# Kernel tuning notes

Measured on AMD Instinct MI355X. Metric: run time of the kernel, lower is better.

## Reference

```python
import jax, jax.numpy as jnp
from jax import lax

D_MODEL = 1024
BATCH = 16
SEQ = 256
DEPTH = 1
DEC_BATCH = 8
DEC_SEQ = 2048
PAST_LEN = 512

GRID_W = 64
EPS = 1e-6
MLA_HEADS = 8
MLA_NOPE = 64
MLA_ROPE = 32
MLA_V = 64
Q_LORA = 256
KV_LORA = 128
ROPE_BASE = 10000.0
ATTN_BLOCK = 128
RET_HEADS = 4
RET_DK = 128
RET_DV = 128
RET_CHUNK = 64
MIX_A = MLA_HEADS * MLA_V
MIX_B = RET_HEADS * RET_DV
IN_SIZES = (Q_LORA, KV_LORA, MLA_ROPE, RET_HEADS * RET_DK, RET_HEADS * RET_DK, MIX_B, MIX_B, D_MODEL, D_MODEL)
D_IN = Q_LORA + KV_LORA + MLA_ROPE + 2 * RET_HEADS * RET_DK + 2 * MIX_B + 2 * D_MODEL
PEER_HEADS = 8
PEER_DQ = 256
N_KEYS = 128
N_EXPERTS = N_KEYS * N_KEYS
PEER_TOPK = 16
PEER_BLOCK = 128


def _split(a, sizes):
    out = []
    start = 0
    for s in sizes:
        out.append(a[..., start:start + s])
        start += s
    return out


def _rmsnorm(x, g):
    xf = x.astype(jnp.float32)
    xf = xf * lax.rsqrt(jnp.mean(xf * xf, axis=-1, keepdims=True) + EPS)
    return xf.astype(x.dtype) * g


def _modulate(h, shift, scale):
    return h * (1 + scale) + shift


def _rope_2d(x):
    T = x.shape[1]
    rows = T // GRID_W
    row = jnp.repeat(jnp.arange(rows, dtype=jnp.float32), GRID_W)
    col = jnp.tile(jnp.arange(GRID_W, dtype=jnp.float32), rows)
    nf = MLA_ROPE // 4
    freqs = jnp.power(ROPE_BASE, -jnp.arange(nf, dtype=jnp.float32) / nf)
    ang = jnp.concatenate([row[:, None] * freqs, col[:, None] * freqs], axis=-1)
    ang = ang.reshape((T,) + (1,) * (x.ndim - 3) + (MLA_ROPE // 2,))
    cos = jnp.cos(ang).astype(x.dtype)
    sin = jnp.sin(ang).astype(x.dtype)
    x1, x2 = x[..., :MLA_ROPE // 2], x[..., MLA_ROPE // 2:]
    return jnp.concatenate([x1 * cos - x2 * sin, x1 * sin + x2 * cos], axis=-1)


def _project(h, w_in, q_norm, kv_norm, w_uq):
    B, T, _ = h.shape
    cq, ckv, kr, rq, rk, rv, rg, ga, gb = _split(h @ w_in, IN_SIZES)
    q = (_rmsnorm(cq, q_norm) @ w_uq).reshape(B, T, MLA_HEADS, MLA_NOPE + MLA_ROPE)
    qn, qr = q[..., :MLA_NOPE], q[..., MLA_NOPE:]
    ckv = _rmsnorm(ckv, kv_norm)
    rq = rq.reshape(B, T, RET_HEADS, RET_DK)
    rk = rk.reshape(B, T, RET_HEADS, RET_DK) * (RET_DK ** -0.5)
    rv = rv.reshape(B, T, RET_HEADS, RET_DV)
    return qn, qr, ckv, kr, rq, rk, rv, rg, ga, gb


def _expand_kv(ckv, w_ukv):
    B, T, _ = ckv.shape
    kv = (ckv @ w_ukv).reshape(B, T, MLA_HEADS, MLA_NOPE + MLA_V)
    return kv[..., :MLA_NOPE], kv[..., MLA_NOPE:]


def _mla_attend(q_nope, q_rope, k_nope, k_rope, v):
    B, Tq, H, _ = q_nope.shape
    nb = Tq // ATTN_BLOCK
    scale = (MLA_NOPE + MLA_ROPE) ** -0.5

    def block(qs):
        qn, qr = qs
        s = jnp.einsum('bqhd,bkhd->bhqk', qn, k_nope) + jnp.einsum('bqhr,bkr->bhqk', qr, k_rope)
        p = jax.nn.softmax(s.astype(jnp.float32) * scale, axis=-1).astype(v.dtype)
        return jnp.einsum('bhqk,bkhd->bqhd', p, v)

    qb = lambda a: jnp.moveaxis(a.reshape(B, nb, ATTN_BLOCK, H, a.shape[-1]), 1, 0)
    out = lax.map(block, (qb(q_nope), qb(q_rope)))
    return jnp.moveaxis(out, 0, 1).reshape(B, Tq, H * MLA_V)


def _retention_dir(q, k, v, decay_logit, s0):
    B, T, H, dk = q.shape
    dv = v.shape[-1]
    C = RET_CHUNK
    n = T // C
    lg = jax.nn.log_sigmoid(decay_logit.astype(jnp.float32))[:, None]
    idx = jnp.arange(C, dtype=jnp.float32)
    diff = idx[:, None] - idx[None, :]
    dmat = jnp.where(diff >= 0, jnp.exp(lg[:, :, None] * jnp.maximum(diff, 0.0)), 0.0)
    q_dec = jnp.exp(lg * (idx + 1.0)).T
    k_dec = jnp.exp(lg * (C - 1.0 - idx)).T
    c_dec = jnp.exp(lg[:, 0] * C)
    chunks = lambda a: jnp.moveaxis(a.astype(jnp.float32).reshape(B, n, C, H, a.shape[-1]), 1, 0)

    def step(S, inp):
        qc, kc, vc = inp
        sc = jnp.einsum('bihd,bjhd->bhij', qc, kc) * dmat
        intra = jnp.einsum('bhij,bjhe->bihe', sc, vc)
        cross = jnp.einsum('bihd,bhde->bihe', qc * q_dec[None, :, :, None], S)
        S_new = S * c_dec[None, :, None, None] + jnp.einsum('bjhd,bjhe->bhde', kc * k_dec[None, :, :, None], vc)
        return S_new, intra + cross

    S_fin, out = lax.scan(step, s0.astype(jnp.float32), (chunks(q), chunks(k), chunks(v)))
    out = jnp.moveaxis(out, 0, 1).reshape(B, T, H, dv)
    return out, S_fin.astype(s0.dtype)


def _retention(rq, rk, rv, rg, logit_f, logit_b, s0_f, s0_b, gn):
    y_f, s_f = _retention_dir(rq, rk, rv, logit_f, s0_f)
    y_b, s_b = _retention_dir(jnp.flip(rq, 1), jnp.flip(rk, 1), jnp.flip(rv, 1), logit_b, s0_b)
    y = y_f + jnp.flip(y_b, 1)
    mu = jnp.mean(y, axis=-1, keepdims=True)
    var = jnp.mean(jnp.square(y - mu), axis=-1, keepdims=True)
    y = ((y - mu) * lax.rsqrt(var + EPS)).astype(rv.dtype)
    B, T = y.shape[0], y.shape[1]
    y = y.reshape(B, T, MIX_B) * gn
    return jax.nn.silu(rg) * y, s_f, s_b


def _merge(attn, ret, ga, gb, w_up_a, w_up_b, w_o):
    return (jax.nn.sigmoid(ga) * (attn @ w_up_a) + jax.nn.sigmoid(gb) * (ret @ w_up_b)) @ w_o


def _peer(h, wq, keys1, keys2, u_tab, v_tab):
    B, T, D = h.shape
    xb_all = h.reshape(-1, PEER_BLOCK, D)

    def block(xb):
        q = (xb @ wq).reshape(PEER_BLOCK, PEER_HEADS, PEER_DQ)
        q1, q2 = q[..., :PEER_DQ // 2], q[..., PEER_DQ // 2:]
        s1 = jnp.einsum('nhd,hkd->nhk', q1, keys1).astype(jnp.float32)
        s2 = jnp.einsum('nhd,hkd->nhk', q2, keys2).astype(jnp.float32)
        v1, i1 = lax.top_k(s1, PEER_TOPK)
        v2, i2 = lax.top_k(s2, PEER_TOPK)
        cand = (v1[..., :, None] + v2[..., None, :]).reshape(PEER_BLOCK, PEER_HEADS, PEER_TOPK * PEER_TOPK)
        vals, ci = lax.top_k(cand, PEER_TOPK)
        e = jnp.take_along_axis(i1, ci // PEER_TOPK, axis=-1) * N_KEYS + jnp.take_along_axis(i2, ci % PEER_TOPK, axis=-1)
        g = jax.nn.softmax(vals, axis=-1).astype(xb.dtype)
        a = jax.nn.gelu(jnp.einsum('nd,nhkd->nhk', xb, u_tab[e]))
        return jnp.einsum('nhk,nhkd->nd', g * a, v_tab[e])

    return lax.map(block, xb_all).reshape(B, T, D)


def setup_inputs(seed: int = 0) -> dict:
    key = jax.random.key(seed)
    ks = iter(jax.random.split(key, 40))
    nrm = lambda shape, s: s * jax.random.normal(next(ks), shape, jnp.float32)
    ones = lambda shape: 1.0 + nrm(shape, 0.01)
    base_logit = jnp.log(jnp.exp2(5.0 + jnp.arange(RET_HEADS, dtype=jnp.float32)) - 1.0)
    return {
        'x_prompt': nrm((BATCH, SEQ, D_MODEL), 1.0),
        'x_sample': nrm((DEC_BATCH, DEC_SEQ, D_MODEL), 1.0),
        'c': nrm((DEC_BATCH, D_MODEL), 1.0),
        'cache_ckv': nrm((DEC_BATCH, DEPTH, PAST_LEN, KV_LORA), 1.0),
        'cache_krope': nrm((DEC_BATCH, DEPTH, PAST_LEN, MLA_ROPE), 1.0),
        'state_ret_fwd': nrm((DEC_BATCH, DEPTH, RET_HEADS, RET_DK, RET_DV), 0.5),
        'state_ret_bwd': nrm((DEC_BATCH, DEPTH, RET_HEADS, RET_DK, RET_DV), 0.5),
        'c_ctx': nrm((D_MODEL,), 1.0),
        'w_mod': nrm((DEPTH, D_MODEL, 6 * D_MODEL), 0.5 * D_MODEL ** -0.5),
        'b_mod': nrm((DEPTH, 6 * D_MODEL), 0.01),
        'norm_mix': ones((DEPTH, D_MODEL)),
        'norm_ffn': ones((DEPTH, D_MODEL)),
        'norm_final': ones((D_MODEL,)),
        'w_in': nrm((DEPTH, D_MODEL, D_IN), D_MODEL ** -0.5),
        'q_norm': ones((DEPTH, Q_LORA)),
        'kv_norm': ones((DEPTH, KV_LORA)),
        'w_uq': nrm((DEPTH, Q_LORA, MLA_HEADS * (MLA_NOPE + MLA_ROPE)), Q_LORA ** -0.5),
        'w_ukv': nrm((DEPTH, KV_LORA, MLA_HEADS * (MLA_NOPE + MLA_V)), KV_LORA ** -0.5),
        'ret_logit_fwd': base_logit[None, :] + nrm((DEPTH, RET_HEADS), 0.01),
        'ret_logit_bwd': base_logit[None, :] + nrm((DEPTH, RET_HEADS), 0.01),
        'ret_gn': ones((DEPTH, MIX_B)),
        'w_up_a': nrm((DEPTH, MIX_A, D_MODEL), MIX_A ** -0.5),
        'w_up_b': nrm((DEPTH, MIX_B, D_MODEL), MIX_B ** -0.5),
        'w_o': nrm((DEPTH, D_MODEL, D_MODEL), D_MODEL ** -0.5),
        'peer_wq': nrm((DEPTH, D_MODEL, PEER_HEADS * PEER_DQ), D_MODEL ** -0.5),
        'peer_keys1': nrm((DEPTH, PEER_HEADS, N_KEYS, PEER_DQ // 2), (PEER_DQ // 2) ** -0.5),
        'peer_keys2': nrm((DEPTH, PEER_HEADS, N_KEYS, PEER_DQ // 2), (PEER_DQ // 2) ** -0.5),
        'peer_u': nrm((DEPTH, N_EXPERTS, D_MODEL), D_MODEL ** -0.5),
        'peer_v': nrm((DEPTH, N_EXPERTS, D_MODEL), 0.1),
    }


def reference(x_prompt, x_sample, c, cache_ckv, cache_krope, state_ret_fwd, state_ret_bwd, c_ctx,
              w_mod, b_mod, norm_mix, norm_ffn, norm_final, w_in, q_norm, kv_norm, w_uq, w_ukv,
              ret_logit_fwd, ret_logit_bwd, ret_gn, w_up_a, w_up_b, w_o,
              peer_wq, peer_keys1, peer_keys2, peer_u, peer_v):
    xp, xs = x_prompt, x_sample
    new_ckv, new_kr, new_sf, new_sb = [], [], [], []
    for l in range(DEPTH):
        mod_c = jax.nn.silu(c_ctx) @ w_mod[l] + b_mod[l]
        mod_s = (jax.nn.silu(c) @ w_mod[l] + b_mod[l])[:, None, :]
        sh1c, sc1c, g1c, sh2c, sc2c, g2c = _split(mod_c, (D_MODEL,) * 6)
        sh1s, sc1s, g1s, sh2s, sc2s, g2s = _split(mod_s, (D_MODEL,) * 6)

        h = _modulate(_rmsnorm(xp, norm_mix[l]), sh1c, sc1c)
        qn, qr, ckv, kr, rq, rk, rv, rg, ga, gb = _project(h, w_in[l], q_norm[l], kv_norm[l], w_uq[l])
        kn, v = _expand_kv(ckv, w_ukv[l])
        attn = _mla_attend(qn, qr, kn, kr, v)
        zero = jnp.zeros((xp.shape[0], RET_HEADS, RET_DK, RET_DV), xp.dtype)
        ret, sf, sb = _retention(rq, rk, rv, rg, ret_logit_fwd[l], ret_logit_bwd[l], zero, zero, ret_gn[l])
        xp = xp + g1c * _merge(attn, ret, ga, gb, w_up_a[l], w_up_b[l], w_o[l])
        h = _modulate(_rmsnorm(xp, norm_ffn[l]), sh2c, sc2c)
        xp = xp + g2c * _peer(h, peer_wq[l], peer_keys1[l], peer_keys2[l], peer_u[l], peer_v[l])
        new_ckv.append(ckv)
        new_kr.append(kr)
        new_sf.append(sf)
        new_sb.append(sb)

        h = _modulate(_rmsnorm(xs, norm_mix[l]), sh1s, sc1s)
        qn, qr, ckv_s, kr_s, rq, rk, rv, rg, ga, gb = _project(h, w_in[l], q_norm[l], kv_norm[l], w_uq[l])
        qr = _rope_2d(qr)
        kr_s = _rope_2d(kr_s)
        ckv_all = jnp.concatenate([ckv_s, cache_ckv[:, l]], axis=1)
        kr_all = jnp.concatenate([kr_s, cache_krope[:, l]], axis=1)
        kn, v = _expand_kv(ckv_all, w_ukv[l])
        attn = _mla_attend(qn, qr, kn, kr_all, v)
        ret, _, _ = _retention(rq, rk, rv, rg, ret_logit_fwd[l], ret_logit_bwd[l],
# ... rest of the reference not shown
```

## Files before the change

kernel.hip:

```cpp
#include <hip/hip_runtime.h>
#include <hip/hip_cooperative_groups.h>
#include <cstdio>
namespace cg = cooperative_groups;

#define DI __device__ __forceinline__
typedef unsigned short bf16_t;
using bf16x8 = __attribute__((ext_vector_type(8))) short;
using f32x4 = __attribute__((ext_vector_type(4))) float;
using u32x4 = __attribute__((ext_vector_type(4))) unsigned;
using u32x2 = __attribute__((ext_vector_type(2))) unsigned;

#ifndef N_LAUNCH_SPLIT
#define N_LAUNCH_SPLIT 0
#endif

constexpr int NTOK = 20480, NPT = 4096, DM = 1024;
constexpr int NPHASE = 17;
constexpr size_t MiB = 1u << 20;
constexpr size_t OFF_WINT = 0, OFF_WUQT = 9 * MiB, OFF_WUKVT = 9 * MiB + 512 * 1024, OFF_WUPAT = 10 * MiB,
                 OFF_WUPBT = 11 * MiB, OFF_WOT = 12 * MiB, OFF_WCT = 14 * MiB, OFF_WPQB = 18 * MiB,
                 OFF_KEYSB = 22 * MiB, OFF_MOD = 22 * MiB + 512 * 1024, OFF_BAR = 22 * MiB + 768 * 1024, OFF_ROPE = 23 * MiB, A0 = 24 * MiB;
constexpr size_t OFF_PD = A0 + 104 * MiB, OFF_H1 = A0 + 0, OFF_CQ = A0 + 40 * MiB, OFF_CKVRAW = A0 + 50 * MiB, OFF_KRRAW = A0 + 60 * MiB,
                 OFF_RQ = A0 + 63 * MiB, OFF_RK = A0 + 83 * MiB, OFF_KT = A0 + 103 * MiB, OFF_VT = A0 + 123 * MiB,
                 OFF_SRG = A0 + 143 * MiB, OFF_CKVALL = A0 + 163 * MiB, OFF_KRALL = A0 + 169 * MiB,
                 OFF_UF = A0 + 171 * MiB, OFF_UB = A0 + 187 * MiB,
                 OFF_SF = A0 + 0, OFF_SB = A0 + 8 * MiB, OFF_RET = A0 + 16 * MiB,
                 OFF_Q = A0 + 63 * MiB, OFF_KN = A0 + 93 * MiB, OFF_VTA = A0 + 117 * MiB, OFF_ATTN = A0 + 141 * MiB,
                 OFF_M = A0 + 163 * MiB,
                 OFF_H2 = A0 + 56 * MiB, OFF_TABU = A0 + 36 * MiB, OFF_TABV = A0 + 0, OFF_INVU = A0 + 52 * MiB,
                 OFF_INVV = A0 + 53 * MiB, OFF_ELIST = A0 + 16 * MiB, OFF_GLIST = A0 + 26 * MiB, OFF_SCORES = A0 + 104 * MiB;
constexpr size_t OUT_CKV = 20971520, OUT_KR = 21495808, OUT_SF = 21626880, OUT_SB = 22675456;
constexpr int NKV = 24576;
constexpr int SMEM_BYTES = 73728;

struct Params {
  const float *x_prompt, *x_sample, *c, *cache_ckv, *cache_krope, *st_f, *st_b, *c_ctx, *w_mod, *b_mod, *norm_mix,
      *norm_ffn, *norm_final, *w_in, *q_norm, *kv_norm, *w_uq, *w_ukv, *lg_f, *lg_b, *ret_gn, *w_up_a, *w_up_b, *w_o,
      *peer_wq, *keys1, *keys2, *peer_u, *peer_v;
  float* out;
  char* ws;
};

DI unsigned f2bf(float x) {
  unsigned u = __float_as_uint(x);
  u += 0x7fffu + ((u >> 16) & 1u);
  return u >> 16;
}
DI float bf2f(unsigned b) { return __uint_as_float(b << 16); }
typedef __bf16 hbf16x2_t __attribute__((ext_vector_type(2)));
typedef float hf32x2_t __attribute__((ext_vector_type(2)));
DI unsigned pack2(float a, float b) {
  hf32x2_t f = {a, b};
  return __builtin_bit_cast(unsigned, __builtin_convertvector(f, hbf16x2_t));
}
DI float ex2(float x) { return __builtin_amdgcn_exp2f(x); }
DI float bflo(unsigned u) { return __uint_as_float(u << 16); }
DI float bfhi(unsigned u) { return __uint_as_float(u & 0xffff0000u); }
DI float wsum(float v) {
#pragma unroll
  for (int o = 32; o > 0; o >>= 1) v += __shfl_xor(v, o);
  return v;
}
DI float sigmoidf_(float x) { return __builtin_amdgcn_rcpf(1.f + __builtin_amdgcn_exp2f(-1.4426950408889634f * x)); }
DI float siluf_(float x) { return x * __builtin_amdgcn_rcpf(1.f + __builtin_amdgcn_exp2f(-1.4426950408889634f * x)); }
DI float geluf_(float x) { return 0.5f * x * (1.f + tanhf(0.7978845608028654f * (x + 0.044715f * x * x * x))); }
DI const float* xrow(const Params& p, int tok) {
  return tok < NPT ? p.x_prompt + (size_t)tok * DM : p.x_sample + (size_t)(tok - NPT) * DM;
}
DI int modidx(int tok) { return tok < NPT ? 0 : 1 + ((tok - NPT) >> 11); }
DI int kvrow(int tok) {
  if (tok < NPT) return tok;
  int t = tok - NPT;
  return NPT + (t >> 11) * 2560 + (t & 2047);
}
DI void st_bf16x16(bf16_t* dst, const float (&v)[16]) {
  u32x4 a, b;
  a[0] = pack2(v[0], v[1]); a[1] = pack2(v[2], v[3]); a[2] = pack2(v[4], v[5]); a[3] = pack2(v[6], v[7]);
  b[0] = pack2(v[8], v[9]); b[1] = pack2(v[10], v[11]); b[2] = pack2(v[12], v[13]); b[3] = pack2(v[14], v[15]);
  *(u32x4*)dst = a;
  *(u32x4*)(dst + 8) = b;
}
DI void st_f32x16(float* dst, const float (&v)[16]) {
#pragma unroll
  for (int i = 0; i < 4; ++i) *(float4*)(dst + 4 * i) = make_float4(v[4 * i], v[4 * i + 1], v[4 * i + 2], v[4 * i + 3]);
}
DI void ld_bf16x16(const bf16_t* src, float (&v)[16]) {
  u32x4 a = *(const u32x4*)src, b = *(const u32x4*)(src + 8);
#pragma unroll
  for (int i = 0; i < 4; ++i) {
    v[2 * i] = bflo(a[i]); v[2 * i + 1] = bfhi(a[i]);
    v[8 + 2 * i] = bflo(b[i]); v[8 + 2 * i + 1] = bfhi(b[i]);
  }
}

constexpr int LDK = 64;
DI void gemm_issue0(const bf16_t* __restrict__ A, int lda, const bf16_t* __restrict__ B, int ldb, u32x4 (&ra)[4], u32x4 (&rb)[4]) {
  const int tid = threadIdx.x;
#pragma unroll
  for (int i = 0; i < 4; ++i) {
    const int c = tid + 256 * i;
    const int r = c >> 3, k8 = (c & 7) * 8;
    ra[i] = *(const u32x4*)(A + (size_t)r * lda + k8);
    rb[i] = *(const u32x4*)(B + (size_t)r * ldb + k8);
  }
}
template <int SCALE>
DI void gemm_kloop_pre(f32x4 (&acc)[4][4], const bf16_t* __restrict__ A, int lda, const bf16_t* __restrict__ B, int ldb,
                       int K, char* smem, float sc_a, float sc_b, u32x4 (&ra)[4], u32x4 (&rb)[4]) {
  bf16_t* As = (bf16_t*)smem;
  bf16_t* Bs = As + 128 * LDK;
  const int tid = threadIdx.x, lane = tid & 63, w = tid >> 6, wm = w >> 1, wn = w & 1, l15 = lane & 15, g = lane >> 4;
  int arow[4], kc[4], ldsa[4], ldsb[4];
#pragma unroll
  for (int i = 0; i < 4; ++i) {
    int c = tid + 256 * i;
    int r = c >> 3;
    kc[i] = (c & 7) * 8;
    arow[i] = r;
    int rr = r & 63;
    int rho = (r & 64) | (((rr >> 2) & 3) << 4) | ((rr >> 4) << 2) | (rr & 3);
    ldsa[i] = rho * LDK + (((c & 7) ^ ((rho >> 1) & 7)) * 8);
    ldsb[i] = r * LDK + (((c & 7) ^ ((r >> 1) & 7)) * 8);
  }
  __syncthreads();
#pragma unroll
  for (int i = 0; i < 4; ++i) {
    *(u32x4*)(As + ldsa[i]) = ra[i];
    *(u32x4*)(Bs + ldsb[i]) = rb[i];
  }
  if (64 < K) {
#pragma unroll
    for (int i = 0; i < 4; ++i) {
      ra[i] = *(const u32x4*)(A + (size_t)arow[i] * lda + 64 + kc[i]);
      rb[i] = *(const u32x4*)(B + (size_t)arow[i] * ldb + 64 + kc[i]);
    }
  }
  __syncthreads();
  int buf = 0;
  for (int k0 = 0; k0 < K; k0 += 64, buf ^= 1) {
    const bf16_t* Ac = As + buf * (256 * LDK);
    const bf16_t* Bc = Bs + buf * (256 * LDK);
#pragma unroll
    for (int ks = 0; ks < 2; ++ks) {
      bf16x8 af[4], bfr[4];
#pragma unroll
      for (int f = 0; f < 4; ++f)
        af[f] = *(const bf16x8*)(Ac + (wm * 64 + f * 16 + l15) * LDK + (((ks * 4 + g) ^ (l15 >> 1)) * 8));
#pragma unroll
      for (int c = 0; c < 4; ++c)
        bfr[c] = *(const bf16x8*)(Bc + (wn * 64 + c * 16 + l15) * LDK + (((ks * 4 + g) ^ (l15 >> 1)) * 8));
      if (SCALE) {
        float fac[8];
#pragma unroll
        for (int i = 0; i < 8; ++i) fac[i] = ex2(sc_a + sc_b * (float)(k0 + ks * 32 + g * 8 + i));
#pragma unroll
        for (int f = 0; f < 4; ++f) {
          u32x4 u = __builtin_bit_cast(u32x4, af[f]);
#pragma unroll
          for (int i = 0; i < 4; ++i) u[i] = pack2(bflo(u[i]) * fac[2 * i], bfhi(u[i]) * fac[2 * i + 1]);
          af[f] = __builtin_bit_cast(bf16x8, u);
        }
      }
#pragma unroll
      for (int f = 0; f < 4; ++f)
#pragma unroll
        for (int c = 0; c < 4; ++c) acc[f][c] = __builtin_amdgcn_mfma_f32_16x16x32_bf16(af[f], bfr[c], acc[f][c], 0, 0, 0);
    }
    if (k0 + 64 < K) {
      bf16_t* An = As + (buf ^ 1) * (256 * LDK);
      bf16_t* Bn = Bs + (buf ^ 1) * (256 * LDK);
#pragma unroll
      for (int i = 0; i < 4; ++i) {
        *(u32x4*)(An + ldsa[i]) = ra[i];
        *(u32x4*)(Bn + ldsb[i]) = rb[i];
      }
      if (k0 + 128 < K) {
#pragma unroll
        for (int i = 0; i < 4; ++i) {
          ra[i] = *(const u32x4*)(A + (size_t)arow[i] * lda + k0 + 128 + kc[i]);
          rb[i] = *(const u32x4*)(B + (size_t)arow[i] * ldb + k0 + 128 + kc[i]);
        }
      }
      __syncthreads();
    }
  }
}
template <int SCALE>
DI void gemm_kloop(f32x4 (&acc)[4][4], const bf16_t* __restrict__ A, int lda, const bf16_t* __restrict__ B, int ldb,
                   int K, char* smem, float sc_a, float sc_b) {
  u32x4 ra[4], rb[4];
  gemm_issue0(A, lda, B, ldb, ra, rb);
  gemm_kloop_pre<SCALE>(acc, A, lda, B, ldb, K, smem, sc_a, sc_b, ra, rb);
}
DI void acc_zero(f32x4 (&acc)[4][4]) {
#pragma unroll
  for (int f = 0; f < 4; ++f)
#pragma unroll
    for (int c = 0; c < 4; ++c) acc[f][c] = f32x4{0.f, 0.f, 0.f, 0.f};
}
template <class F>
DI void epilogue(const f32x4 (&acc)[4][4], F&& epi) {
  const int tid = threadIdx.x, lane = tid & 63, w = tid >> 6, wm = w >> 1, wn = w & 1, l15 = lane & 15, g = lane >> 4;
#pragma unroll
  for (int c = 0; c < 4; ++c) {
    float v[16];
#pragma unroll
    for (int f = 0; f < 4; ++f)
#pragma unroll
      for (int j = 0; j < 4; ++j) v[f * 4 + j] = acc[f][c][j];
    epi(wm * 64 + 16 * g, wn * 64 + c * 16 + l15, v);
  }
}
DI bool tile_map(int it, int Ft, int Tt, int fsplit, int& ft, int& tt) {
  const int bid = blockIdx.x, nb = gridDim.x;
  int xcd = bid & 7, loc = bid >> 3, nloc = nb >> 3;
  if (loc >= nloc) return false;
  int fg = xcd % fsplit, tg = xcd / fsplit, tsplit = 8 / fsplit;
  int Fg = Ft / fsplit, Tg = Tt / tsplit;
  int i = loc + it * nloc;
  if (i >= Fg * Tg) return false;
  ft = fg * Fg + i % Fg;
  tt = tg * Tg + i / Fg;
  return true;
}
DI int vbid() {
  const int bid = blockIdx.x, nb = gridDim.x;
  if (nb & 7) return bid;
  return (bid & 7) * (nb >> 3) + (bid >> 3);
}

DI int colmap(int mode, int np) {
  if (mode == 1) return np < 416 ? np : (np < 512 ? -1 : np - 96);
  if (mode == 2) return np < 512 ? ((np >> 6) * 128 + (np & 63)) : (((np - 512) >> 6) * 128 + 64 + ((np - 512) & 63));
  return np;
}
DI void tconv_tile(const float* __restrict__ src, int ldsrc, bf16_t* __restrict__ dst, int K, int kt, int nt, int mode,
                   char* smem) {
  float* lds = (float*)smem;
  const int tid = threadIdx.x;
  {
    int col = tid & 63, rq = tid >> 6;
    int n = colmap(mode, nt * 64 + col);
#pragma unroll 4
    for (int r = 0; r < 16; ++r) {
      int kl = r * 4 + rq;
      float v = n >= 0 ? src[(size_t)(kt * 64 + kl) * ldsrc + n] : 0.f;
      lds[kl * 65 + col] = v;
    }
  }
  __syncthreads();
  {
    int nl = tid >> 2, kq = (tid & 3) * 16;
    float v[16];
#pragma unroll
    for (int i = 0; i < 16; ++i) v[i] = lds[(kq + i) * 65 + nl];
    st_bf16x16(dst + (size_t)(nt * 64 + nl) * K + kt * 64 + kq, v);
  }
  __syncthreads();
}
DI void mod_item(const Params& p, int item, char* smem) {
  float* sil = (float*)smem;
  const int tid = threadIdx.x;
  const int cg_ = item >> 2, slab = item & 3, kbase = slab * 256;
  for (int i = tid; i < 9 * 256; i += 256) {
    int j = i >> 8, k = kbase + (i & 255);
    float cv = j == 0 ? p.c_ctx[k] : p.c[(j - 1) * 1024 + k];
    sil[i] = siluf_(cv);
  }
  __syncthreads();
  const int kq = tid >> 6, nn = tid & 63, n0 = cg_ * 64;
  float acc[9];
#pragma unroll
  for (int j = 0; j < 9; ++j) acc[j] = 0.f;
#pragma unroll 1
  for (int i0 = 0; i0 < 64; i0 += 16) {
    float wv[16];
#pragma unroll
    for (int i = 0; i < 16; ++i) wv[i] = p.w_mod[(size_t)(kbase + kq + 4 * (i0 + i)) * 6144 + n0 + nn];
#pragma unroll
    for (int i = 0; i < 16; ++i)
#pragma unroll
      for (int j = 0; j < 9; ++j) acc[j] += sil[j * 256 + kq + 4 * (i0 + i)] * wv[i];
  }
  __syncthreads();
  float* part = (float*)smem + 9 * 256;
#pragma unroll
  for (int j = 0; j < 9; ++j) part[(kq * 9 + j) * 64 + nn] = acc[j];
  __syncthreads();
  float* mod = (float*)(p.ws + OFF_MOD);
  for (int i = tid; i < 9 * 64; i += 256) {
    int j = i >> 6, n = i & 63;
    float s = part[(0 * 9 + j) * 64 + n] + part[(1 * 9 + j) * 64 + n] + part[(2 * 9 + j) * 64 + n] + part[(3 * 9 + j) * 64 + n];
    if (slab == 0) s += p.b_mod[n0 + n];
    atomicAdd(mod + j * 6144 + n0 + n, s);
  }
  __syncthreads();
}
DI void conv_flat(const float* __restrict__ src, bf16_t* __restrict__ dst, size_t n) {
  size_t i = ((size_t)blockIdx.x * 256 + threadIdx.x) * 8;
  const size_t stride = (size_t)gridDim.x * 256 * 8;
  for (; i < n; i += stride) {
    float4 a = *(const float4*)(src + i), b = *(const float4*)(src + i + 4);
    u32x4 o;
    o[0] = pack2(a.x, a.y); o[1] = pack2(a.z, a.w); o[2] = pack2(b.x, b.y); o[3] = pack2(b.z, b.w);
    *(u32x4*)(dst + i) = o;
  }
}
DI void phase0(const Params& p, char* smem) {
  const int bid = blockIdx.x, nb = gridDim.x;
  char* ws = p.ws;
  const int n_mod = 384;
  const int t_in = 16 * 72, t_uq = 4 * 12, t_ukv = 2 * 16, t_upa = 8 * 16, t_upb = 8 * 16, t_o = 16 * 16;
  const int total = n_mod + t_in + t_uq + t_ukv + t_upa + t_upb + t_o;
  for (int it = bid; it < total; it += nb) {
    int i = it;
    if (i < n_mod) { mod_item(p, i, smem); continue; }
    i -= n_mod;
    if (i < t_in) { tconv_tile(p.w_in, 4512, (bf16_t*)(ws + OFF_WINT), 1024, i / 72, i % 72, 1, smem); continue; }
    i -= t_in;
    if (i < t_uq) { tconv_tile(p.w_uq, 768, (bf16_t*)(ws + OFF_WUQT), 256, i / 12, i % 12, 0, smem); continue; }
    i -= t_uq;
    if (i < t_ukv) { tconv_tile(p.w_ukv, 1024, (bf16_t*)(ws + OFF_WUKVT), 128, i / 16, i % 16, 2, smem); continue; }
    i -= t_ukv;
    if (i < t_upa) { tconv_tile(p.w_up_a, 1024, (bf16_t*)(ws + OFF_WUPAT), 512, i / 16, i % 16, 0, smem); continue; }
    i -= t_upa;
    if (i < t_upb) { tconv_tile(p.w_up_b, 1024, (bf16_t*)(ws + OFF_WUPBT), 512, i / 16, i % 16, 0, smem); continue; }
    i -= t_upb;
    tconv_tile(p.w_o, 1024, (bf16_t*)(ws + OFF_WOT), 1024, i / 16, i % 16, 0, smem);
  }
  conv_flat(p.peer_wq, (bf16_t*)(ws + OFF_WPQB), (size_t)1024 * 2048);
  {
    size_t i = ((size_t)bid * 256 + threadIdx.x) * 8;
    const size_t stride = (size_t)nb * 256 * 8;
    bf16_t* kb = (bf16_t*)(ws + OFF_KEYSB);
    for (; i < (size_t)2 * 131072; i += stride) {
      int half = i >= 131072;
      size_t s = i - (size_t)half * 131072;
      int h = (int)(s >> 14);
      size_t r = s & 16383;
      const float* src = (half ? p.keys2 : p.keys1) + s;
      float4 a = *(const float4*)(src), b = *(const float4*)(src + 4);
      u32x4 o;
      o[0] = pack2(a.x, a.y); o[1] = pack2(a.z, a.w); o[2] = pack2(b.x, b.y); o[3] = pack2(b.z, b.w);
      *(u32x4*)(kb + ((size_t)(h * 2 + half) << 14) + r) = o;
    }
  }
  {
    float2* rope = (float2*)(ws + OFF_ROPE);
    for (int idx = bid * 256 + threadIdx.x; idx < 2048 * 16; idx += nb * 256) {
      const int t = idx >> 4, a = idx & 15;
      const float pos = (a < 8) ? (float)(t >> 6) : (float)(t & 63);
      const float fr = exp2f(-(float)(a & 7) * 1.6609640474436813f);
      float sn, cs;
      sincosf(pos * fr, &sn, &cs);
      rope[idx] = make_float2(cs, sn);
    }
  }
}

DI void rows_norm_mod(const Params& p, const float* nw, int sh_off, int sc_off, bool from_out, bf16_t* dst) {
  const int lane = threadIdx.x & 63, w = threadIdx.x >> 6;
  const float* mod = (const float*)(p.ws + OFF_MOD);
  for (int tok = blockIdx.x * 4 + w; tok < NTOK; tok += gridDim.x * 4) {
    const float* xr = from_out ? p.out + (size_t)tok * DM : xrow(p, tok);
    const float* mj = mod + modidx(tok) * 6144;
    float4 xv[4];
    float ss = 0.f;
#pragma unroll
    for (int i = 0; i < 4; ++i) {
      xv[i] = *(const float4*)(xr + (i * 64 + lane) * 4);
      ss += xv[i].x * xv[i].x + xv[i].y * xv[i].y + xv[i].z * xv[i].z + xv[i].w * xv[i].w;
    }
    ss = wsum(ss);
    float rstd = rsqrtf(ss * (1.f / 1024.f) + 1e-6f);
#pragma unroll
    for (int i = 0; i < 4; ++i) {
      int e = (i * 64 + lane) * 4;
      float4 nv = *(const float4*)(nw + e), sh = *(const float4*)(mj + sh_off + e), sc = *(const float4*)(mj + sc_off + e);
      float h0 = (xv[i].x * rstd) * nv.x * (1.f + sc.x) + sh.x;
      float h1 = (xv[i].y * rstd) * nv.y * (1.f + sc.y) + sh.y;
      float h2 = (xv[i].z * rstd) * nv.z * (1.f + sc.z) + sh.z;
      float h3 = (xv[i].w * rstd) * nv.w * (1.f + sc.w) + sh.w;
      u32x2 o;
      o[0] = pack2(h0, h1); o[1] = pack2(h2, h3);
      *(u32x2*)(dst + (size_t)tok * DM + e) = o;
    }
  }
}
DI void phase1(const Params& p, char* smem) {
  rows_norm_mod(p, p.norm_mix, 0, 1024, false, (bf16_t*)(p.ws + OFF_H1));
  const bf16_t* wpq = (const bf16_t*)(p.ws + OFF_WPQB);
  const bf16_t* kb = (const bf16_t*)(p.ws + OFF_KEYSB);
  bf16_t* wct = (bf16_t*)(p.ws + OFF_WCT);
  for (int it = blockIdx.x; it < 128; it += gridDim.x) {
    int hh = it >> 3, mt = it & 7;
    f32x4 acc[4][4];
    acc_zero(acc);
    gemm_kloop<0>(acc, wpq + (size_t)(mt * 128) * 2048 + hh * 128, 2048, kb + (size_t)hh * 16384, 128, 128, smem, 0.f, 0.f);
    epilogue(acc, [&](int m, int n, float (&v)[16]) { st_bf16x16(wct + (size_t)(hh * 128 + n) * 1024 + mt * 128 + m, v); });
  }
}

DI void phase2(const Params& p, char* smem) {
  char* ws = p.ws;
  const bf16_t* winT = (const bf16_t*)(ws + OFF_WINT);
  const bf16_t* h1 = (const bf16_t*)(ws + OFF_H1);
  bf16_t* cq = (bf16_t*)(ws + OFF_CQ);
  float* ckvraw = (float*)(ws + OFF_CKVRAW);
  float* krraw = (float*)(ws + OFF_KRRAW);
  bf16_t* rq = (bf16_t*)(ws + OFF_RQ);
  bf16_t* rk = (bf16_t*)(ws + OFF_RK);
  bf16_t* kT = (bf16_t*)(ws + OFF_KT);
  bf16_t* vT = (bf16_t*)(ws + OFF_VT);
  bf16_t* srg = (bf16_t*)(ws + OFF_SRG);
  bf16_t* sga = (bf16_t*)p.out;
  bf16_t* sgb = sga + (size_t)NTOK * 1024;
  u32x4 pra[4], prb[4];
  int ft, tt;
  bool have = tile_map(0, 36, 160, 4, ft, tt);
  if (have) {
    const bf16_t* W0 = winT + (size_t)ft * 128 * 1024;
    const bf16_t* H0 = h1 + (size_t)tt * 128 * 1024;
    const bool sw = ft >= 8 && ft < 16;
    gemm_issue0(sw ? H0 : W0, 1024, sw ? W0 : H0, 1024, pra, prb);
  }
  for (int it = 0; have; ++it) {
    f32x4 acc[4][4];
    acc_zero(acc);
    const bf16_t* W = winT + (size_t)ft * 128 * 1024;
    const bf16_t* H = h1 + (size_t)tt * 128 * 1024;
    const int tok0 = tt * 128, f0 = ft * 128;
    const bool swp = ft >= 8 && ft < 16;
    gemm_kloop_pre<0>(acc, swp ? H : W, 1024, swp ? W : H, 1024, 1024, smem, 0.f, 0.f, pra, prb);
    int ft2 = 0, tt2 = 0;
    const bool have2 = tile_map(it + 1, 36, 160, 4, ft2, tt2);
    if (have2) {
      const bf16_t* W2 = winT + (size_t)ft2 * 128 * 1024;
      const bf16_t* H2 = h1 + (size_t)tt2 * 128 * 1024;
      const bool sw2 = ft2 >= 8 && ft2 < 16;
      gemm_issue0(sw2 ? H2 : W2, 1024, sw2 ? W2 : H2, 1024, pra, prb);
    }
    if (ft >= 8 && ft < 16) {
      if (ft < 12) {
        epilogue(acc, [&](int m, int n, float (&v)[16]) {
          int feat = f0 - 1024 + n, tok = tok0 + m;
#pragma unroll
          for (int i = 0; i < 16; ++i) v[i] *= 0.08838834764831845f;
          st_bf16x16(kT + (size_t)feat * NTOK + tok, v);
#pragma unroll
          for (int i = 0; i < 16; ++i) rk[(size_t)(tok + i) * 512 + feat] = (bf16_t)f2bf(v[i]);
        });
      } else {
        epilogue(acc, [&](int m, int n, float (&v)[16]) {
          int feat = f0 - 1536 + n, tok = tok0 + m;
          st_bf16x16(vT + (size_t)feat * NTOK + tok, v);
        });
      }
    } else {
      if (ft < 2) {
        epilogue(acc, [&](int m, int n, float (&v)[16]) { st_bf16x16(cq + (size_t)(tok0 + n) * 256 + f0 + m, v); });
      } else if (ft == 2) {
        epilogue(acc, [&](int m, int n, float (&v)[16]) { st_f32x16(ckvraw + (size_t)(tok0 + n) * 128 + m, v); });
      } else if (ft == 3) {
        epilogue(acc, [&](int m, int n, float (&v)[16]) {
          if (m < 32) st_f32x16(krraw + (size_t)(tok0 + n) * 32 + m, v);
        });
      } else if (ft < 8) {
        epilogue(acc, [&](int m, int n, float (&v)[16]) { st_bf16x16(rq + (size_t)(tok0 + n) * 512 + f0 - 512 + m, v); });
      } else if (ft < 20) {
        epilogue(acc, [&](int m, int n, float (&v)[16]) {
#pragma unroll
          for (int i = 0; i < 16; ++i) v[i] = siluf_(v[i]);
          st_bf16x16(srg + (size_t)(tok0 + n) * 512 + f0 - 2048 + m, v);
        });
      } else if (ft < 28) {
        epilogue(acc, [&](int m, int n, float (&v)[16]) {
#pragma unroll
          for (int i = 0; i < 16; ++i) v[i] = sigmoidf_(v[i]);
          st_bf16x16(sga + (size_t)(tok0 + n) * 1024 + f0 - 2560 + m, v);
        });
      } else {
        epilogue(acc, [&](int m, int n, float (&v)[16]) {
#pragma unroll
          for (int i = 0; i < 16; ++i) v[i] = sigmoidf_(v[i]);
          st_bf16x16(sgb + (size_t)(tok0 + n) * 1024 + f0 - 3584 + m, v);
        });
      }
    }
    ft = ft2; tt = tt2; have = have2;
  }
}

DI float log2gamma(float logit) { return -log1pf(expf(-logit)) * 1.4426950408889634f; }
DI void phase3(const Params& p, char* smem) {
  char* ws = p.ws;
  const int lane = threadIdx.x & 63, w = threadIdx.x >> 6;
  bf16_t* cq = (bf16_t*)(ws + OFF_CQ);
  const float* ckvraw = (const float*)(ws + OFF_CKVRAW);
  const float* krraw = (const float*)(ws + OFF_KRRAW);
  bf16_t* ckvall = (bf16_t*)(ws + OFF_CKVALL);
  bf16_t* krall = (bf16_t*)(ws + OFF_KRALL);
  for (int r = blockIdx.x * 4 + w; r < NTOK + 4096; r += gridDim.x * 4) {
    if (r < NTOK) {
      const int tok = r;
      {
        u32x2 u = *(const u32x2*)(cq + (size_t)tok * 256 + lane * 4);
        float a0 = bflo(u[0]), a1 = bfhi(u[0]), a2 = bflo(u[1]), a3 = bfhi(u[1]);
        float ss = wsum(a0 * a0 + a1 * a1 + a2 * a2 + a3 * a3);
        float rstd = rsqrtf(ss * (1.f / 256.f) + 1e-6f);
        float4 nq = *(const float4*)(p.q_norm + lane * 4);
        u32x2 o;
        o[0] = pack2(a0 * rstd * nq.x, a1 * rstd * nq.y);
        o[1] = pack2(a2 * rstd * nq.z, a3 * rstd * nq.w);
        *(u32x2*)(cq + (size_t)tok * 256 + lane * 4) = o;
      }
      const int row = kvrow(tok);
      {
        float2 v = *(const float2*)(ckvraw + (size_t)tok * 128 + lane * 2);
        float ss = wsum(v.x * v.x + v.y * v.y);
        float rstd = rsqrtf(ss * (1.f / 128.f) + 1e-6f);
        float2 nk = *(const float2*)(p.kv_norm + lane * 2);
        float o0 = v.x * rstd * nk.x, o1 = v.y * rstd * nk.y;
        if (tok < NPT) *(float2*)(p.out + OUT_CKV + (size_t)tok * 128 + lane * 2) = make_float2(o0, o1);
        *(unsigned*)(ckvall + (size_t)row * 128 + lane * 2) = pack2(o0, o1);
      }
      if (lane < 32) {
        float own = krraw[(size_t)tok * 32 + lane];
        float o = own;
        if (tok < NPT) {
          p.out[OUT_KR + (size_t)tok * 32 + lane] = own;
        } else {
          float partner = krraw[(size_t)tok * 32 + (lane ^ 16)];
          int t = (tok - NPT) & 2047;
          const float2 csn = ((const float2*)(ws + OFF_ROPE))[t * 16 + (lane & 15)];
          const float cs = csn.x, sn = csn.y;
          o = lane < 16 ? own * cs - partner * sn : partner * sn + own * cs;
        }
        krall[(size_t)row * 32 + lane] = (bf16_t)f2bf(o);
      }
    } else {
      const int cr = r - NTOK;
      const int b = cr >> 9, pos = cr & 511;
      const int row = NPT + b * 2560 + 2048 + pos;
      float2 v = *(const float2*)(p.cache_ckv + (size_t)cr * 128 + lane * 2);
      *(unsigned*)(ckvall + (size_t)row * 128 + lane * 2) = pack2(v.x, v.y);
      if (lane < 32) krall[(size_t)row * 32 + lane] = (bf16_t)f2bf(p.cache_krope[(size_t)cr * 32 + lane]);
    }
  }
  const bf16_t* kT = (const bf16_t*)(ws + OFF_KT);
  const bf16_t* vT = (const bf16_t*)(ws + OFF_VT);
  float* Uf = (float*)(ws + OFF_UF);
  float* Ub = (float*)(ws + OFF_UB);
  for (int it = blockIdx.x; it < 320; it += gridDim.x) {
    const int blk = it >> 2, h = it & 3;
    const float l2f = log2gamma(p.lg_f[h]), l2b = log2gamma(p.lg_b[h]);
    const bf16_t* Kp = kT + (size_t)(h * 128) * NTOK + blk * 256;
    const bf16_t* Vp = vT + (size_t)(h * 128) * NTOK + blk * 256;
#pragma unroll 1
    for (int dir = 0; dir < 2; ++dir) {
      const float sa = dir ? 0.f : l2f * 255.f, sb = dir ? l2b : -l2f;
      f32x4 acc[4][4];
      acc_zero(acc);
      if (blk < 16) {
        gemm_kloop<1>(acc, Vp, NTOK, Kp, NTOK, 256, smem, sa, sb);
        float* dst = p.out + (dir ? OUT_SB : OUT_SF) + (size_t)(blk * 4 + h) * 16384;
        epilogue(acc, [&](int m, int n, float (&v)[16]) { st_f32x16(dst + n * 128 + m, v); });
      } else {
        gemm_kloop<1>(acc, Kp, NTOK, Vp, NTOK, 256, smem, sa, sb);
        float* dst = (dir ? Ub : Uf) + (size_t)((blk - 16) * 4 + h) * 16384;
        epilogue(acc, [&](int m, int n, float (&v)[16]) { st_f32x16(dst + n * 128 + m, v); });
      }
    }
  }
}

DI void phase4(const Params& p) {
  char* ws = p.ws;
  const float* Uf = (const float*)(ws + OFF_UF);
  const float* Ub = (const float*)(ws + OFF_UB);
  bf16_t* Sf = (bf16_t*)(ws + OFF_SF);
  bf16_t* Sb = (bf16_t*)(ws + OFF_SB);
  for (int idx = blockIdx.x * 256 + threadIdx.x; idx < (1 << 20); idx += gridDim.x * 256) {
    int d = idx & 127, e = (idx >> 7) & 127, h = (idx >> 14) & 3, b = (idx >> 16) & 7, dir = idx >> 19;
    size_t eo = (size_t)e * 128 + d;
    if (dir == 0) {
      float cf = exp2f(log2gamma(p.lg_f[h]) * 256.f);
      float S = p.st_f[(size_t)(b * 4 + h) * 16384 + d * 128 + e];
#pragma unroll
      for (int blk = 0; blk < 8; ++blk) {
        size_t o = (size_t)((b * 8 + blk) * 4 + h) * 16384 + eo;
        Sf[o] = (bf16_t)f2bf(S);
        S = cf * S + Uf[o];
      }
    } else {
      float cb = exp2f(log2gamma(p.lg_b[h]) * 256.f);
      float S = p.st_b[(size_t)(b * 4 + h) * 16384 + d * 128 + e];
#pragma unroll
      for (int blk = 7; blk >= 0; --blk) {
        size_t o = (size_t)((b * 8 + blk) * 4 + h) * 16384 + eo;
        Sb[o] = (bf16_t)f2bf(S);
        S = cb * S + Ub[o];
      }
    }
  }
}

DI bf16x8 scale_frag(bf16x8 q, float s) {
  u32x4 u = __builtin_bit_cast(u32x4, q);
#pragma unroll
  for (int i = 0; i < 4; ++i) u[i] = pack2(bflo(u[i]) * s, bfhi(u[i]) * s);
  return __builtin_bit_cast(bf16x8, u);
}
constexpr int NQT = 1;
DI void phase5(const Params& p, char* smem) {
  char* ws = p.ws;
  const bf16_t* rq = (const bf16_t*)(ws + OFF_RQ);
  const bf16_t* rk = (const bf16_t*)(ws + OFF_RK);
  const bf16_t* vT = (const bf16_t*)(ws + OFF_VT);
  const bf16_t* srg = (const bf16_t*)(ws + OFF_SRG);
  const bf16_t* Sf = (const bf16_t*)(ws + OFF_SF);
  const bf16_t* Sb = (const bf16_t*)(ws + OFF_SB);
  bf16_t* ret = (bf16_t*)(ws + OFF_RET);
  bf16_t* Ks0 = (bf16_t*)smem;
  const int tid = threadIdx.x, lane = tid & 63, w = tid >> 6, l15 = lane & 15, g = lane >> 4;
  for (int item = vbid(); item < 640 * (2 / NQT); item += gridDim.x) {
    const int qb = item >> 2, h = item & 3, blk = (qb * NQT) >> 2;
    const float l2f = log2gamma(p.lg_f[h]), l2b = log2gamma(p.lg_b[h]);
    const int tokw = qb * (64 * NQT) + w * (16 * NQT);
    bf16x8 Q[NQT][4];
#pragma unroll
    for (int qt = 0; qt < NQT; ++qt)
#pragma unroll
      for (int ks = 0; ks < 4; ++ks)
        Q[qt][ks] = *(const bf16x8*)(rq + (size_t)(tokw + qt * 16 + l15) * 512 + h * 128 + ks * 32 + g * 8);
    f32x4 o[8][NQT];
#pragma unroll
    for (int et = 0; et < 8; ++et)
#pragma unroll
      for (int qt = 0; qt < NQT; ++qt) o[et][qt] = f32x4{0.f, 0.f, 0.f, 0.f};
    u32x4 rk_[4], rv_[4];
    auto gload = [&](int kt) {
      const int key0 = blk * 256 + kt * 64;
#pragma unroll
      for (int i = 0; i < 4; ++i) {
        int c = tid + 256 * i;
        int r = c >> 4, cc = (c & 15) * 8;
        rk_[i] = *(const u32x4*)(rk + (size_t)(key0 + r) * 512 + h * 128 + cc);
        int e = c >> 3, c2 = (c & 7) * 8;
        rv_[i] = *(const u32x4*)(vT + (size_t)(h * 128 + e) * NTOK + key0 + c2);
      }
    };
    auto lstore = [&](int b_) {
      bf16_t* Kd = Ks0 + b_ * 18432;
      bf16_t* Vd = Kd + 64 * 144;
#pragma unroll
      for (int i = 0; i < 4; ++i) {
        int c = tid + 256 * i;
        int r = c >> 4, cc = (c & 15) * 8;
        *(u32x4*)(Kd + r * 144 + cc) = rk_[i];
        int e = c >> 3, c2 = (c & 7) * 8;
        *(u32x4*)(Vd + e * 72 + c2) = rv_[i];
      }
    };
    gload(0);
    __syncthreads();
    lstore(0);
    gload(1);
    __syncthreads();
#pragma unroll 1
    for (int kt = 0; kt < 4; ++kt) {
      const bf16_t* Ks = Ks0 + (kt & 1) * 18432;
      const bf16_t* Vs = Ks + 64 * 144;
      bf16x8 P[NQT][2];
#pragma unroll
      for (int qt = 0; qt < NQT; ++qt) {
        f32x4 s[4];
#pragma unroll
        for (int kk = 0; kk < 4; ++kk) s[kk] = f32x4{0.f, 0.f, 0.f, 0.f};
#pragma unroll
        for (int ks = 0; ks < 4; ++ks) {
#pragma unroll
          for (int kk = 0; kk < 4; ++kk) {
            bf16x8 a = *(const bf16x8*)(Ks + (kk * 16 + l15) * 144 + ks * 32 + g * 8);
            s[kk] = __builtin_amdgcn_mfma_f32_16x16x32_bf16(a, Q[qt][ks], s[kk], 0, 0, 0);
          }
        }
        const int iq = (tokw + qt * 16 + l15) & 255;
#pragma unroll
        for (int kk = 0; kk < 4; ++kk) {
#pragma unroll
          for (int j = 0; j < 4; ++j) {
            int jk = kt * 64 + kk * 16 + 4 * g + j;
            int diff = iq - jk;
            float dm = diff > 0 ? ex2(l2f * (float)diff) : (diff < 0 ? ex2(l2b * (float)(-diff)) : 2.f);
            s[kk][j] *= dm;
          }
        }
#pragma unroll
        for (int k2 = 0; k2 < 2; ++k2) {
          u32x4 u;
          u[0] = pack2(s[2 * k2][0], s[2 * k2][1]);
          u[1] = pack2(s[2 * k2][2], s[2 * k2][3]);
          u[2] = pack2(s[2 * k2 + 1][0], s[2 * k2 + 1][1]);
          u[3] = pack2(s[2 * k2 + 1][2], s[2 * k2 + 1][3]);
          P[qt][k2] = __builtin_bit_cast(bf16x8, u);
        }
      }
#pragma unroll
      for (int k2 = 0; k2 < 2; ++k2) {
#pragma unroll
        for (int et = 0; et < 8; ++et) {
          u32x2 lo = *(const u32x2*)(Vs + (et * 16 + l15) * 72 + k2 * 32 + 4 * g);
          u32x2 hi = *(const u32x2*)(Vs + (et * 16 + l15) * 72 + k2 * 32 + 16 + 4 * g);
          u32x4 u;
          u[0] = lo[0]; u[1] = lo[1]; u[2] = hi[0]; u[3] = hi[1];
          bf16x8 a = __builtin_bit_cast(bf16x8, u);
#pragma unroll
          for (int qt = 0; qt < NQT; ++qt) o[et][qt] = __builtin_amdgcn_mfma_f32_16x16x32_bf16(a, P[qt][k2], o[et][qt], 0, 0, 0);
        }
      }
      if (kt + 1 < 4) {
        lstore((kt + 1) & 1);
        if (kt + 2 < 4) gload(kt + 2);
        __syncthreads();
      }
    }
    if (blk >= 16) {
      bf16_t* SL = (bf16_t*)smem;
      __syncthreads();
#pragma unroll
      for (int dir = 0; dir < 2; ++dir) {
        const bf16_t* S = (dir ? Sb : Sf) + (size_t)((blk - 16) * 4 + h) * 16384;
#pragma unroll
        for (int i = 0; i < 8; ++i) {
          int c = tid + 256 * i;
          int e = c >> 4, cc = (c & 15) * 8;
          *(u32x4*)(SL + dir * (128 * 144) + e * 144 + cc) = *(const u32x4*)(S + e * 128 + cc);
        }
      }
      __syncthreads();
#pragma unroll 1
      for (int dir = 0; dir < 2; ++dir) {
        const bf16_t* S = SL + dir * (128 * 144);
        float dq[NQT];
#pragma unroll
        for (int qt = 0; qt < NQT; ++qt) {
          int iq = (tokw + qt * 16 + l15) & 255;
          dq[qt] = dir ? exp2f(l2b * (float)(256 - iq)) : exp2f(l2f * (float)(iq + 1));
        }
#pragma unroll
        for (int ks = 0; ks < 4; ++ks) {
          bf16x8 qs[NQT];
#pragma unroll
          for (int qt = 0; qt < NQT; ++qt) qs[qt] = scale_frag(Q[qt][ks], dq[qt]);
#pragma unroll
          for (int et = 0; et < 8; ++et) {
            bf16x8 a = *(const bf16x8*)(S + (et * 16 + l15) * 144 + ks * 32 + g * 8);
#pragma unroll
            for (int qt = 0; qt < NQT; ++qt) o[et][qt] = __builtin_amdgcn_mfma_f32_16x16x32_bf16(a, qs[qt], o[et][qt], 0, 0, 0);
          }
        }
      }
    }
#pragma unroll
    for (int qt = 0; qt < NQT; ++qt) {
      const int tok = tokw + qt * 16 + l15;
      float s1 = 0.f;
#pragma unroll
      for (int et = 0; et < 8; ++et)
#pragma unroll
        for (int j = 0; j < 4; ++j) s1 += o[et][qt][j];
      s1 += __shfl_xor(s1, 16);
      s1 += __shfl_xor(s1, 32);
      const float mu = s1 * (1.f / 128.f);
      float s2 = 0.f;
#pragma unroll
      for (int et = 0; et < 8; ++et)
#pragma unroll
        for (int j = 0; j < 4; ++j) {
          float dlt = o[et][qt][j] - mu;
          s2 += dlt * dlt;
        }
      s2 += __shfl_xor(s2, 16);
      s2 += __shfl_xor(s2, 32);
      const float rstd = rsqrtf(s2 * (1.f / 128.f) + 1e-6f);
#pragma unroll
      for (int et = 0; et < 8; ++et) {
        const int e = h * 128 + et * 16 + 4 * g;
        float4 gn = *(const float4*)(p.ret_gn + e);
        u32x2 sg = *(const u32x2*)(srg + (size_t)tok * 512 + e);
        u32x2 ov;
        ov[0] = pack2((o[et][qt][0] - mu) * rstd * gn.x * bflo(sg[0]), (o[et][qt][1] - mu) * rstd * gn.y * bfhi(sg[0]));
// ... 950 lines not shown
```

Before: 1.541 ms.

## Defer side weight conversions and PEER key GEMM into phase2 tail blocks

Phase 0 now converts only the modulation and input-projection weights. The other weight transposes (w_uq, w_ukv, w_up_a/b, w_o) and the PEER combined-weight GEMM move out of phase 0 and phase 1 into a side_weights routine. That routine runs at the end of phase 2 on blocks that are idle in the last partial wave of the 720 projection tiles. This shortens the critical path before the big input projection and fills tail idle time. An empty asm barrier on tid is also added in tconv_tile and mod_item, likely to control register allocation or code generation.

```diff
diff --git a/kernel.hip b/kernel.hip
--- a/kernel.hip
+++ b/kernel.hip
@@ -237,7 +237,8 @@
 DI void tconv_tile(const float* __restrict__ src, int ldsrc, bf16_t* __restrict__ dst, int K, int kt, int nt, int mode,
                    char* smem) {
   float* lds = (float*)smem;
-  const int tid = threadIdx.x;
+  int tid = threadIdx.x;
+  asm volatile("" : "+v"(tid));
   {
     int col = tid & 63, rq = tid >> 6;
     int n = colmap(mode, nt * 64 + col);
@@ -260,7 +261,8 @@
 }
 DI void mod_item(const Params& p, int item, char* smem) {
   float* sil = (float*)smem;
-  const int tid = threadIdx.x;
+  int tid = threadIdx.x;
+  asm volatile("" : "+v"(tid));
   const int cg_ = item >> 2, slab = item & 3, kbase = slab * 256;
   for (int i = tid; i < 9 * 256; i += 256) {
     int j = i >> 8, k = kbase + (i & 255);
@@ -311,22 +313,13 @@
   char* ws = p.ws;
   const int n_mod = 384;
   const int t_in = 16 * 72, t_uq = 4 * 12, t_ukv = 2 * 16, t_upa = 8 * 16, t_upb = 8 * 16, t_o = 16 * 16;
-  const int total = n_mod + t_in + t_uq + t_ukv + t_upa + t_upb + t_o;
+  const int total = n_mod + t_in;
+  (void)t_uq; (void)t_ukv; (void)t_upa; (void)t_upb; (void)t_o;
   for (int it = bid; it < total; it += nb) {
     int i = it;
     if (i < n_mod) { mod_item(p, i, smem); continue; }
     i -= n_mod;
-    if (i < t_in) { tconv_tile(p.w_in, 4512, (bf16_t*)(ws + OFF_WINT), 1024, i / 72, i % 72, 1, smem); continue; }
-    i -= t_in;
-    if (i < t_uq) { tconv_tile(p.w_uq, 768, (bf16_t*)(ws + OFF_WUQT), 256, i / 12, i % 12, 0, smem); continue; }
-    i -= t_uq;
-    if (i < t_ukv) { tconv_tile(p.w_ukv, 1024, (bf16_t*)(ws + OFF_WUKVT), 128, i / 16, i % 16, 2, smem); continue; }
-    i -= t_ukv;
-    if (i < t_upa) { tconv_tile(p.w_up_a, 1024, (bf16_t*)(ws + OFF_WUPAT), 512, i / 16, i % 16, 0, smem); continue; }
-    i -= t_upa;
-    if (i < t_upb) { tconv_tile(p.w_up_b, 1024, (bf16_t*)(ws + OFF_WUPBT), 512, i / 16, i % 16, 0, smem); continue; }
-    i -= t_upb;
-    tconv_tile(p.w_o, 1024, (bf16_t*)(ws + OFF_WOT), 1024, i / 16, i % 16, 0, smem);
+    tconv_tile(p.w_in, 4512, (bf16_t*)(ws + OFF_WINT), 1024, i / 72, i % 72, 1, smem);
   }
   conv_flat(p.peer_wq, (bf16_t*)(ws + OFF_WPQB), (size_t)1024 * 2048);
   {
@@ -389,15 +382,35 @@
 }
 DI void phase1(const Params& p, char* smem) {
   rows_norm_mod(p, p.norm_mix, 0, 1024, false, (bf16_t*)(p.ws + OFF_H1));
-  const bf16_t* wpq = (const bf16_t*)(p.ws + OFF_WPQB);
-  const bf16_t* kb = (const bf16_t*)(p.ws + OFF_KEYSB);
-  bf16_t* wct = (bf16_t*)(p.ws + OFF_WCT);
-  for (int it = blockIdx.x; it < 128; it += gridDim.x) {
-    int hh = it >> 3, mt = it & 7;
-    f32x4 acc[4][4];
-    acc_zero(acc);
-    gemm_kloop<0>(acc, wpq + (size_t)(mt * 128) * 2048 + hh * 128, 2048, kb + (size_t)hh * 16384, 128, 128, smem, 0.f, 0.f);
-    epilogue(acc, [&](int m, int n, float (&v)[16]) { st_bf16x16(wct + (size_t)(hh * 128 + n) * 1024 + mt * 128 + m, v); });
+}
+DI void side_weights(const Params& p, char* smem, int rank, int nwork) {
+  char* ws = p.ws;
+  const int t_uq = 4 * 12, t_ukv = 2 * 16, t_upa = 8 * 16, t_upb = 8 * 16, t_o = 16 * 16, t_wc = 128;
+  const int total = t_uq + t_ukv + t_upa + t_upb + t_o + t_wc;
+  const bf16_t* wpq = (const bf16_t*)(ws + OFF_WPQB);
+  const bf16_t* kb = (const bf16_t*)(ws + OFF_KEYSB);
+  bf16_t* wct = (bf16_t*)(ws + OFF_WCT);
+  for (int it = rank; it < total; it += nwork) {
+    int i = it;
+    if (i < t_wc) {
+      int hh = i >> 3, mt = i & 7;
+      f32x4 acc[4][4];
+      acc_zero(acc);
+      gemm_kloop<0>(acc, wpq + (size_t)(mt * 128) * 2048 + hh * 128, 2048, kb + (size_t)hh * 16384, 128, 128, smem, 0.f, 0.f);
+      epilogue(acc, [&](int m, int n, float (&v)[16]) { st_bf16x16(wct + (size_t)(hh * 128 + n) * 1024 + mt * 128 + m, v); });
+      __syncthreads();
+      continue;
+    }
+    i -= t_wc;
+    if (i < t_uq) { tconv_tile(p.w_uq, 768, (bf16_t*)(ws + OFF_WUQT), 256, i / 12, i % 12, 0, smem); continue; }
+    i -= t_uq;
+    if (i < t_ukv) { tconv_tile(p.w_ukv, 1024, (bf16_t*)(ws + OFF_WUKVT), 128, i / 16, i % 16, 2, smem); continue; }
+    i -= t_ukv;
+    if (i < t_upa) { tconv_tile(p.w_up_a, 1024, (bf16_t*)(ws + OFF_WUPAT), 512, i / 16, i % 16, 0, smem); continue; }
+    i -= t_upa;
+    if (i < t_upb) { tconv_tile(p.w_up_b, 1024, (bf16_t*)(ws + OFF_WUPBT), 512, i / 16, i % 16, 0, smem); continue; }
+    i -= t_upb;
+    tconv_tile(p.w_o, 1024, (bf16_t*)(ws + OFF_WOT), 1024, i / 16, i % 16, 0, smem);
   }
 }
 
@@ -488,6 +501,12 @@
       }
     }
     ft = ft2; tt = tt2; have = have2;
+  }
+  {
+    const int nloc = gridDim.x >> 3, loc = blockIdx.x >> 3;
+    const int rem = nloc > 0 ? (720 % nloc) : 0;
+    if (nloc == 0 || rem == 0) side_weights(p, smem, blockIdx.x, gridDim.x);
+    else if (loc >= rem && loc < nloc) side_weights(p, smem, (loc - rem) * 8 + (blockIdx.x & 7), (nloc - rem) * 8);
   }
 }
 
```

Result: no change. 1.535 ms (-0.4%).
